# Kernel optimization log

Measured on AMD Instinct MI355X. Metric: run time of the kernel, lower is better.

The kernel has to match this reference:

```python
import jax
import jax.numpy as jnp
from jax import lax
import numpy as np

D_MODEL = 1024
BATCH = 32
SEQ = 256
DEPTH = 2
DEC_BATCH = 2
DEC_SEQ = 2048
PAST_LEN = 512

GRID_W = 64
N_BRANCH = 4
BRANCH_W = 256
MLA_HEADS = 4
MLA_Q_LORA = 256
MLA_KV_LORA = 128
MLA_NOPE = 64
MLA_ROPE = 32
MLA_V = 64
MLA_SCALE = (MLA_NOPE + MLA_ROPE) ** -0.5
FNET_GROUPS = 4
FNET_CH = BRANCH_W // FNET_GROUPS
GLA_HEADS = 4
GLA_DK = 32
GLA_DV = 64
GLA_GATE_RANK = 16
GLA_TAU = 16.0
GLA_CHUNK = 64
SWA_HEADS = 4
SWA_KV_HEADS = 2
SWA_GROUP = SWA_HEADS // SWA_KV_HEADS
SWA_HEAD_DIM = 64
SWA_WINDOW = 128
SWA_SCALE = SWA_HEAD_DIM ** -0.5
ATTN_BLOCK = 128
PEER_HEADS = 8
PEER_N_KEYS = 128
PEER_N_EXPERTS = PEER_N_KEYS * PEER_N_KEYS
PEER_KEY_DIM = 256
PEER_HALF = PEER_KEY_DIM // 2
PEER_TOPK = 16
PEER_TOKEN_BLOCK = 128

ROPE_THETA = 10000.0
NORM_EPS = 1e-6
DEEPNORM_ALPHA = (2.0 * DEPTH) ** 0.25
DEEPNORM_BETA = (8.0 * DEPTH) ** -0.25

IN_SPLITS = (
    ('mla_q', MLA_Q_LORA),
    ('mla_kv', MLA_KV_LORA + MLA_ROPE),
    ('fnet', BRANCH_W),
    ('gla_q', GLA_HEADS * GLA_DK),
    ('gla_k', GLA_HEADS * GLA_DK),
    ('gla_v', GLA_HEADS * GLA_DV),
    ('gla_g', BRANCH_W),
    ('gla_af', GLA_GATE_RANK),
    ('gla_ab', GLA_GATE_RANK),
    ('swa_q', SWA_HEADS * SWA_HEAD_DIM),
    ('swa_k', SWA_KV_HEADS * SWA_HEAD_DIM),
    ('swa_v', SWA_KV_HEADS * SWA_HEAD_DIM),
    ('gates', N_BRANCH * D_MODEL),
)
IN_NAMES = tuple(n for n, _ in IN_SPLITS)
IN_OFFSETS = tuple(int(o) for o in np.cumsum([w for _, w in IN_SPLITS])[:-1])
IN_WIDTH = int(sum(w for _, w in IN_SPLITS))


def layer_norm(x, g=None, b=None):
    xf = x.astype(jnp.float32)
    mu = jnp.mean(xf, -1, keepdims=True)
    var = jnp.mean(jnp.square(xf - mu), -1, keepdims=True)
    y = (xf - mu) * lax.rsqrt(var + NORM_EPS)
    if g is not None:
        y = y * g.astype(jnp.float32) + b.astype(jnp.float32)
    return y.astype(x.dtype)


def rms_norm(x, g):
    xf = x.astype(jnp.float32)
    y = xf * lax.rsqrt(jnp.mean(xf * xf, -1, keepdims=True) + NORM_EPS) * g.astype(jnp.float32)
    return y.astype(x.dtype)


def axial_rope(x):
    n = x.shape[-2]
    half = x.shape[-1] // 2
    t = jnp.arange(n)
    rows = (t // GRID_W).astype(jnp.float32)
    cols = (t % GRID_W).astype(jnp.float32)
    freqs = ROPE_THETA ** (-jnp.arange(0, half, 2, dtype=jnp.float32) / half)

    def rot(xa, pos):
        ang = pos[:, None] * freqs[None, :]
        cos, sin = jnp.cos(ang), jnp.sin(ang)
        x1, x2 = xa[..., :half // 2], xa[..., half // 2:]
        return jnp.concatenate([x1 * cos - x2 * sin, x2 * cos + x1 * sin], -1)

    xf = x.astype(jnp.float32)
    return jnp.concatenate([rot(xf[..., :half], rows), rot(xf[..., half:], cols)], -1).astype(x.dtype)


def softmax_with_sink(s, sink):
    if sink is None:
        return jax.nn.softmax(s, -1)
    s_all = jnp.concatenate([s, jnp.broadcast_to(sink, s[..., :1].shape)], -1)
    return jax.nn.softmax(s_all, -1)[..., :-1]


def dense_attention(q, k, v, scale, sink=None):
    b, hk, g, sq, dk = q.shape
    nb = sq // ATTN_BLOCK
    qb = jnp.moveaxis(q.reshape(b, hk, g, nb, ATTN_BLOCK, dk), 3, 0)
    sink_b = None if sink is None else sink.astype(jnp.float32)[None, :, :, None, None]

    def one_block(qi):
        s = jnp.einsum('bhgqd,bhkd->bhgqk', qi, k, preferred_element_type=jnp.float32) * scale
        p = softmax_with_sink(s, sink_b)
        return jnp.einsum('bhgqk,bhkd->bhgqd', p.astype(v.dtype), v)

    o = lax.map(one_block, qb)
    return jnp.moveaxis(o, 0, 3).reshape(b, hk, g, sq, v.shape[-1])


def windowed_attention(q, k, v, k_ctx, v_ctx, sink):
    b, hk, g, s, dh = q.shape
    blk = SWA_WINDOW
    nb = s // blk
    qb = q.reshape(b, hk, g, nb, blk, dh)

    def band(x):
        xp = jnp.pad(x, ((0, 0), (0, 0), (blk, blk), (0, 0))).reshape(b, hk, nb + 2, blk, x.shape[-1])
        return jnp.concatenate([xp[:, :, :-2], xp[:, :, 1:-1], xp[:, :, 2:]], axis=3)

    kb, vb = band(k), band(v)
    qpos = jnp.arange(nb)[:, None] * blk + jnp.arange(blk)[None, :]
    kpos = (jnp.arange(nb)[:, None] - 1) * blk + jnp.arange(3 * blk)[None, :]
    rel = kpos[:, None, :] - qpos[:, :, None]
    valid = (jnp.abs(rel) <= SWA_WINDOW) & (kpos[:, None, :] >= 0) & (kpos[:, None, :] < s)
    s_band = jnp.einsum('bhgnqd,bhnkd->bhgnqk', qb, kb, preferred_element_type=jnp.float32) * SWA_SCALE
    s_band = jnp.where(valid, s_band, -jnp.inf)
    s_ctx = jnp.einsum('bhgnqd,bhld->bhgnql', qb, k_ctx, preferred_element_type=jnp.float32) * SWA_SCALE
    p = softmax_with_sink(jnp.concatenate([s_band, s_ctx], -1),
                          sink.astype(jnp.float32)[None, :, :, None, None, None])
    p_band, p_ctx = p[..., :3 * blk], p[..., 3 * blk:]
    o = (jnp.einsum('bhgnqk,bhnkd->bhgnqd', p_band.astype(v.dtype), vb)
         + jnp.einsum('bhgnql,bhld->bhgnqd', p_ctx.astype(v.dtype), v_ctx))
    return o.reshape(b, hk, g, s, dh)


def gla_scan(q, k, v, log_a, s0):
    b, s, h, dk = q.shape
    dv = v.shape[-1]
    n = s // GLA_CHUNK
    f32 = jnp.float32
    qc, kc, vc, ac = [t.astype(f32).reshape(b, n, GLA_CHUNK, h, t.shape[-1]) for t in (q, k, v, log_a)]
    cum = jnp.cumsum(ac, axis=2)
    causal = jnp.tril(jnp.ones((GLA_CHUNK, GLA_CHUNK), dtype=bool))
    decay = jnp.exp(jnp.minimum(cum[:, :, :, None] - cum[:, :, None, :], 0.0))
    att = jnp.sum(qc[:, :, :, None] * kc[:, :, None, :] * decay, -1)
    att = jnp.where(causal[:, :, None], att, 0.0)
    o_intra = jnp.einsum('bntsh,bnshv->bnthv', att, vc)
    last = cum[:, :, -1:]
    u = jnp.einsum('bnshk,bnshv->bnhkv', kc * jnp.exp(last - cum), vc)
    g = jnp.exp(last[:, :, 0])

    def step(state, xs):
        g_n, u_n = xs
        return g_n[..., None] * state + u_n, state

    s_final, s_in = lax.scan(step, s0.astype(f32), (jnp.moveaxis(g, 1, 0), jnp.moveaxis(u, 1, 0)))
    s_in = jnp.moveaxis(s_in, 0, 1)
    o_inter = jnp.einsum('bnthk,bnhkv->bnthv', qc * jnp.exp(cum), s_in)
    return (o_intra + o_inter).reshape(b, s, h, dv).astype(v.dtype), s_final.astype(v.dtype)


def gla_bidirectional(parts, lp, s0_fwd, s0_bwd):
    b, s, _ = parts['gla_q'].shape
    q = parts['gla_q'].reshape(b, s, GLA_HEADS, GLA_DK) * (GLA_DK ** -0.5)
    k = parts['gla_k'].reshape(b, s, GLA_HEADS, GLA_DK)
    v = parts['gla_v'].reshape(b, s, GLA_HEADS, GLA_DV)

    def log_decay(a_low, w2, b2):
        z = (a_low @ w2 + b2).astype(jnp.float32)
        return (jax.nn.log_sigmoid(z) / GLA_TAU).reshape(b, s, GLA_HEADS, GLA_DK)

    la_f = log_decay(parts['gla_af'], lp['w_gla_a_fwd'], lp['b_gla_a_fwd'])
    la_b = log_decay(parts['gla_ab'], lp['w_gla_a_bwd'], lp['b_gla_a_bwd'])
    o_f, s_f = gla_scan(q, k, v, la_f, s0_fwd)
    flip = lambda t: jnp.flip(t, axis=1)
    o_b, s_b = gla_scan(flip(q), flip(k), flip(v), flip(la_b), s0_bwd)
    o = rms_norm(o_f + flip(o_b), lp['gla_norm']).reshape(b, s, BRANCH_W)
    return o * jax.nn.silu(parts['gla_g']), s_f, s_b


def fourier_mix(f):
    b, s, _ = f.shape
    fg = f.astype(jnp.float32).reshape(b, s, FNET_GROUPS, FNET_CH)
    return jnp.fft.fft2(fg, axes=(1, 3), norm='ortho').real.reshape(b, s, BRANCH_W).astype(f.dtype)


def mla_project(parts, lp, positional):
    b, s, _ = parts['mla_q'].shape
    q = (rms_norm(parts['mla_q'], lp['mla_q_norm']) @ lp['w_uq'])
    q = q.reshape(b, s, MLA_HEADS, MLA_NOPE + MLA_ROPE).transpose(0, 2, 1, 3)
    q_nope, q_rope = q[..., :MLA_NOPE], q[..., MLA_NOPE:]
    ckv = rms_norm(parts['mla_kv'][..., :MLA_KV_LORA], lp['mla_kv_norm'])
    k_rope = parts['mla_kv'][..., MLA_KV_LORA:]
    if positional:
        q_rope = axial_rope(q_rope)
        k_rope = axial_rope(k_rope)
    return jnp.concatenate([q_nope, q_rope], -1), ckv, k_rope


def mla_expand(ckv, k_rope, w_ukv):
    b, s, _ = ckv.shape
    kv = (ckv @ w_ukv).reshape(b, s, MLA_HEADS, MLA_NOPE + MLA_V).transpose(0, 2, 1, 3)
    k_nope, v = kv[..., :MLA_NOPE], kv[..., MLA_NOPE:]
    k = jnp.concatenate([k_nope, jnp.broadcast_to(k_rope[:, None], (b, MLA_HEADS, s, MLA_ROPE))], -1)
    return k, v


def mla_attend(q, k, v):
    o = dense_attention(q[:, :, None], k, v, MLA_SCALE)[:, :, 0]
    b, h, s, dv = o.shape
    return o.transpose(0, 2, 1, 3).reshape(b, s, h * dv)


def swa_project(parts, positional):
    b, s, _ = parts['swa_q'].shape
    q = parts['swa_q'].reshape(b, s, SWA_KV_HEADS, SWA_GROUP, SWA_HEAD_DIM).transpose(0, 2, 3, 1, 4)
    k = parts['swa_k'].reshape(b, s, SWA_KV_HEADS, SWA_HEAD_DIM).transpose(0, 2, 1, 3)
    v = parts['swa_v'].reshape(b, s, SWA_KV_HEADS, SWA_HEAD_DIM).transpose(0, 2, 1, 3)
    if positional:
        q = axial_rope(q)
        k = axial_rope(k)
    return q, k, v


def swa_merge_heads(o):
    b, hk, g, s, dh = o.shape
    return o.transpose(0, 3, 1, 2, 4).reshape(b, s, hk * g * dh)


def merge_branches(branches, gates, lp):
    b, s = branches.shape[:2]
    proj = jnp.einsum('bsnc,ncd->bsnd', branches, lp['w_branch'])
    g = jax.nn.sigmoid(gates.reshape(b, s, N_BRANCH, D_MODEL))
    return jnp.sum(g * proj, axis=2) @ lp['w_out']


def context_mixer(u, lp):
# ... rest of the reference not shown
```

## Files before the change

kernel.hip:

```cpp
#include <hip/hip_runtime.h>
#include <hip/hip_cooperative_groups.h>
#include <cstdio>
#include <cstdint>
namespace cg = cooperative_groups;

#ifndef MULTI
#define MULTI 0
#endif

typedef unsigned short bf16_t;
using bf16x8 = __attribute__((ext_vector_type(8))) short;
using f32x4 = __attribute__((ext_vector_type(4))) float;
using u32x4 = __attribute__((ext_vector_type(4))) unsigned int;

#define T_ALL 12288
#define T_CTX 8192
#define NEG_INF (-__builtin_inff())

__device__ __forceinline__ int tidx() {
  int t = threadIdx.x;
  asm volatile("" : "+v"(t));
  return t;
}
__device__ __forceinline__ bf16_t f2bf(float f) {
  unsigned u = __float_as_uint(f);
  u += 0x7fffu + ((u >> 16) & 1u);
  return (bf16_t)(u >> 16);
}
__device__ __forceinline__ float bf2f(bf16_t b) { return __uint_as_float(((unsigned)b) << 16); }
__device__ __forceinline__ float wsum_shfl(float v) {
#pragma unroll
  for (int o = 32; o; o >>= 1) v += __shfl_xor(v, o);
  return v;
}
#define DPP_F(old, src, ctrl, rm) __int_as_float(__builtin_amdgcn_update_dpp(__float_as_int(old), __float_as_int(src), ctrl, rm, 0xf, false))
__device__ __forceinline__ float wsum(float v) {
  v += DPP_F(v, v, 0xB1, 0xf);
  v += DPP_F(v, v, 0x4E, 0xf);
  v += DPP_F(v, v, 0x141, 0xf);
  v += DPP_F(v, v, 0x140, 0xf);
  v += DPP_F(0.f, v, 0x142, 0xa);
  v += DPP_F(0.f, v, 0x143, 0xc);
  return __int_as_float(__builtin_amdgcn_readlane(__float_as_int(v), 63));
}
__device__ __forceinline__ float wmax(float v) {
  v = fmaxf(v, DPP_F(v, v, 0xB1, 0xf));
  v = fmaxf(v, DPP_F(v, v, 0x4E, 0xf));
  v = fmaxf(v, DPP_F(v, v, 0x141, 0xf));
  v = fmaxf(v, DPP_F(v, v, 0x140, 0xf));
  v = fmaxf(v, DPP_F(v, v, 0x142, 0xa));
  v = fmaxf(v, DPP_F(v, v, 0x143, 0xc));
  return __int_as_float(__builtin_amdgcn_readlane(__float_as_int(v), 63));
}
__device__ __forceinline__ float siluf(float x) { return x * __builtin_amdgcn_rcpf(1.f + __expf(-x)); }
__device__ __forceinline__ float sigmf(float x) { return __builtin_amdgcn_rcpf(1.f + __expf(-x)); }
__device__ __forceinline__ float logsigf(float z) { return fminf(z, 0.f) - log1pf(__expf(-fabsf(z))); }
__device__ __forceinline__ int cond_row(int g) { return g < T_CTX ? 0 : 1 + ((g - T_CTX) >> 11); }

struct P {
  const float *x_prompt, *x_sample, *c, *cache_ckv, *cache_krope, *cache_swa_k, *cache_swa_v, *state_gla, *c_ctx,
      *w_ada, *b_ada, *w_in, *mla_q_norm, *w_uq, *mla_kv_norm, *w_ukv, *w_gla_a_fwd, *b_gla_a_fwd, *w_gla_a_bwd,
      *b_gla_a_bwd, *gla_norm, *swa_sink, *w_branch, *w_out, *ln1_g, *ln1_b, *ln2_g, *ln2_b, *w_peer_q, *peer_keys,
      *peer_u, *peer_v;
  float* out;
  char* ws;
};

constexpr size_t OFF_Wt_in = 0ull;
constexpr size_t OFF_Wt_uq = OFF_Wt_in + (((2ull * 6144 * 1024 * 2) + 255ull) & ~255ull);
constexpr size_t OFF_Wt_ukv = OFF_Wt_uq + (((2ull * 384 * 256 * 2) + 255ull) & ~255ull);
constexpr size_t OFF_Wt_br = OFF_Wt_ukv + (((2ull * 512 * 128 * 2) + 255ull) & ~255ull);
constexpr size_t OFF_Wt_out = OFF_Wt_br + (((8ull * 1024 * 256 * 2) + 255ull) & ~255ull);
constexpr size_t OFF_Wt_pq = OFF_Wt_out + (((2ull * 1024 * 1024 * 2) + 255ull) & ~255ull);
constexpr size_t OFF_keysbf = OFF_Wt_pq + (((2ull * 2048 * 1024 * 2) + 255ull) & ~255ull);
constexpr size_t OFF_Cch = OFF_keysbf + (((2ull * 16 * 128 * 128 * 2) + 255ull) & ~255ull);
constexpr size_t OFF_A256 = OFF_Cch + (((128ull * 64 * 2) + 255ull) & ~255ull);
constexpr size_t OFF_A2048 = OFF_A256 + (((256ull * 512 * 2) + 255ull) & ~255ull);
constexpr size_t OFF_mada = OFF_A2048 + (((2048ull * 4096 * 2) + 255ull) & ~255ull);
constexpr size_t OFF_xbuf = OFF_mada + (((2ull * 3 * 6144 * 4) + 255ull) & ~255ull);
constexpr size_t OFF_u = OFF_xbuf + 256ull;
constexpr size_t OFF_hbuf = OFF_u + (((12288ull * 1024 * 2) + 255ull) & ~255ull);
constexpr size_t OFF_gates = OFF_hbuf + (((12288ull * 1984 * 4) + 255ull) & ~255ull);
constexpr size_t OFF_qn = OFF_gates + (((12288ull * 4096 * 2) + 255ull) & ~255ull);
constexpr size_t OFF_ckv_all = OFF_qn + (((12288ull * 256 * 2) + 255ull) & ~255ull);
constexpr size_t OFF_Qa = OFF_ckv_all + (((13312ull * 128 * 2) + 255ull) & ~255ull);
constexpr size_t OFF_Ka_ctx = OFF_Qa + (((12288ull * 384 * 2) + 255ull) & ~255ull);
constexpr size_t OFF_Ka_lat = OFF_Ka_ctx + (((32ull * 4 * 256 * 96 * 2) + 255ull) & ~255ull);
constexpr size_t OFF_Va_ctx = OFF_Ka_lat + (((2ull * 4 * 2560 * 96 * 2) + 255ull) & ~255ull);
constexpr size_t OFF_Va_lat = OFF_Va_ctx + (((32ull * 4 * 256 * 64 * 2) + 255ull) & ~255ull);
constexpr size_t OFF_Qd = OFF_Va_lat + (((2ull * 4 * 2560 * 64 * 2) + 255ull) & ~255ull);
constexpr size_t OFF_Kd_ctx = OFF_Qd + (((12288ull * 256 * 2) + 255ull) & ~255ull);
constexpr size_t OFF_Kd_lat = OFF_Kd_ctx + (((32ull * 2 * 256 * 64 * 2) + 255ull) & ~255ull);
constexpr size_t OFF_Vd_ctx = OFF_Kd_lat + (((2ull * 2 * 2560 * 64 * 2) + 255ull) & ~255ull);
constexpr size_t OFF_Vd_lat = OFF_Vd_ctx + (((32ull * 2 * 256 * 64 * 2) + 255ull) & ~255ull);
constexpr size_t OFF_fnet = OFF_Vd_lat + (((2ull * 2 * 2560 * 64 * 2) + 255ull) & ~255ull);
constexpr size_t OFF_Yt_ctx = OFF_fnet + (((12288ull * 256 * 2) + 255ull) & ~255ull);
constexpr size_t OFF_Yt_lat = OFF_Yt_ctx + (((32ull * 256 * 512 * 2) + 255ull) & ~255ull);
constexpr size_t OFF_br = OFF_Yt_lat + (((2ull * 256 * 4096 * 2) + 255ull) & ~255ull);
constexpr size_t OFF_un = OFF_br + (((12288ull * 1024 * 2) + 255ull) & ~255ull);
constexpr size_t OFF_sin_ = OFF_un + (((1536ull * 2048 * 4) + 255ull) & ~255ull);
constexpr size_t OFF_gn = OFF_sin_ + (((1536ull * 2048 * 4) + 255ull) & ~255ull);
constexpr size_t OFF_pidx = OFF_gn + (((1536ull * 32 * 4) + 255ull) & ~255ull);
constexpr size_t OFF_pw = OFF_pidx + (((12288ull * 128 * 4) + 255ull) & ~255ull);
constexpr size_t OFF_bar = OFF_pw + (((12288ull * 128 * 4) + 255ull) & ~255ull);
constexpr size_t WS_TOTAL_OLD = OFF_pw + (((12288ull * 128 * 4) + 255ull) & ~255ull);
constexpr size_t OFF_tabU = OFF_bar + 16384ull;
constexpr size_t OFF_tabV = OFF_tabU + 2ull * 16384 * 1024;
constexpr size_t WS_TOTAL = OFF_tabV + 2ull * 16384 * 1024;
#define W_tabU ((unsigned char*)(p.ws + OFF_tabU))
#define W_tabV ((unsigned char*)(p.ws + OFF_tabV))
#define W_Wt_in ((bf16_t*)(p.ws + OFF_Wt_in))
#define W_Wt_uq ((bf16_t*)(p.ws + OFF_Wt_uq))
#define W_Wt_ukv ((bf16_t*)(p.ws + OFF_Wt_ukv))
#define W_Wt_br ((bf16_t*)(p.ws + OFF_Wt_br))
#define W_Wt_out ((bf16_t*)(p.ws + OFF_Wt_out))
#define W_Wt_pq ((bf16_t*)(p.ws + OFF_Wt_pq))
#define W_keysbf ((bf16_t*)(p.ws + OFF_keysbf))
#define W_Cch ((bf16_t*)(p.ws + OFF_Cch))
#define W_A256 ((bf16_t*)(p.ws + OFF_A256))
#define W_A2048 ((bf16_t*)(p.ws + OFF_A2048))
#define W_mada ((float*)(p.ws + OFF_mada))
#define W_xbuf ((float*)(p.ws + OFF_xbuf))
#define W_u ((bf16_t*)(p.ws + OFF_u))
#define W_hbuf ((float*)(p.ws + OFF_hbuf))
#define W_gates ((bf16_t*)(p.ws + OFF_gates))
#define W_qn ((bf16_t*)(p.ws + OFF_qn))
#define W_ckv_all ((bf16_t*)(p.ws + OFF_ckv_all))
#define W_Qa ((bf16_t*)(p.ws + OFF_Qa))
#define W_Ka_ctx ((bf16_t*)(p.ws + OFF_Ka_ctx))
#define W_Ka_lat ((bf16_t*)(p.ws + OFF_Ka_lat))
#define W_Va_ctx ((bf16_t*)(p.ws + OFF_Va_ctx))
#define W_Va_lat ((bf16_t*)(p.ws + OFF_Va_lat))
#define W_Qd ((bf16_t*)(p.ws + OFF_Qd))
#define W_Kd_ctx ((bf16_t*)(p.ws + OFF_Kd_ctx))
#define W_Kd_lat ((bf16_t*)(p.ws + OFF_Kd_lat))
#define W_Vd_ctx ((bf16_t*)(p.ws + OFF_Vd_ctx))
#define W_Vd_lat ((bf16_t*)(p.ws + OFF_Vd_lat))
#define W_fnet ((bf16_t*)(p.ws + OFF_fnet))
#define W_Yt_ctx ((bf16_t*)(p.ws + OFF_Yt_ctx))
#define W_Yt_lat ((bf16_t*)(p.ws + OFF_Yt_lat))
#define W_br ((bf16_t*)(p.ws + OFF_br))
#define W_un ((float*)(p.ws + OFF_un))
#define W_sin_ ((float*)(p.ws + OFF_sin_))
#define W_gn ((float*)(p.ws + OFF_gn))
#define W_pidx ((int*)(p.ws + OFF_pidx))
#define W_pw ((float*)(p.ws + OFF_pw))

#define GB_LD 72
#define G_LOAD(RA, RB, KOFF)                                                         \
  _Pragma("unroll") for (int i = 0; i < 4; i++) {                                    \
    int c = tid + i * 256, r = c >> 3, cc = (c & 7) * 8;                             \
    RA[i] = *(const u32x4*)(A + (size_t)r * lda + (KOFF) + cc);                      \
    if (i < NJ) RB[i] = *(const u32x4*)(B + (size_t)r * ldb + (KOFF) + cc);          \
  }
#define G_STORE(RA, RB)                                                              \
  _Pragma("unroll") for (int i = 0; i < 4; i++) {                                    \
    int c = tid + i * 256, r = c >> 3, cc = (c & 7) * 8;                             \
    *(u32x4*)(sa + r * GB_LD + cc) = RA[i];                                          \
    if (i < NJ) *(u32x4*)(sb + r * GB_LD + cc) = RB[i];                              \
  }
#define G_COMPUTE()                                                                  \
  _Pragma("unroll") for (int ks = 0; ks < 2; ks++) {                                 \
    bf16x8 af[4], bfr[NJ];                                                           \
    _Pragma("unroll") for (int i = 0; i < 4; i++)                                    \
      af[i] = *(const bf16x8*)(sa + (wm * 64 + i * 16 + l15) * GB_LD + ks * 32 + l4 * 8); \
    _Pragma("unroll") for (int j = 0; j < NJ; j++)                                   \
      bfr[j] = *(const bf16x8*)(sb + (wn * NJ * 16 + j * 16 + l15) * GB_LD + ks * 32 + l4 * 8); \
    _Pragma("unroll") for (int i = 0; i < 4; i++)                                    \
    _Pragma("unroll") for (int j = 0; j < NJ; j++)                                   \
      acc[i][j] = __builtin_amdgcn_mfma_f32_16x16x32_bf16(af[i], bfr[j], acc[i][j], 0, 0, 0); \
  }
template <int NJ>
__device__ __forceinline__ void gemm_core_t(f32x4 (&acc)[4][NJ], const bf16_t* __restrict__ A, int lda,
                                            const bf16_t* __restrict__ B, int ldb, int K, char* smem) {
  bf16_t* sa = (bf16_t*)smem;
  bf16_t* sb = sa + 128 * GB_LD;
  const int tid = tidx(), lane = tid & 63, w = tid >> 6, wm = w >> 1, wn = w & 1;
  const int l15 = lane & 15, l4 = lane >> 4;
  u32x4 ra0[4], rb0[NJ], ra1[4], rb1[NJ];
  G_LOAD(ra0, rb0, 0);
  if (K > 64) { G_LOAD(ra1, rb1, 64); }
  for (int k0 = 0; k0 < K; k0 += 128) {
    __syncthreads();
    G_STORE(ra0, rb0);
    __syncthreads();
    if (k0 + 128 < K) { G_LOAD(ra0, rb0, k0 + 128); }
    G_COMPUTE();
    if (k0 + 64 < K) {
      __syncthreads();
      G_STORE(ra1, rb1);
      __syncthreads();
      if (k0 + 192 < K) { G_LOAD(ra1, rb1, k0 + 192); }
      G_COMPUTE();
    }
  }
}
#define gemm_core gemm_core_t<4>
#define ZERO_ACC_N(acc, NJ)                                        \
  _Pragma("unroll") for (int i_ = 0; i_ < 4; i_++)                 \
  _Pragma("unroll") for (int j_ = 0; j_ < NJ; j_++) { acc[i_][j_] = f32x4{0.f, 0.f, 0.f, 0.f}; }
#define ZERO_ACC(acc) ZERO_ACC_N(acc, 4)
#define EPI_LOOP_N(acc, m0, n0, NJ, ...)                                                   \
  {                                                                                        \
    const int lane_ = tidx() & 63, w_ = tidx() >> 6, wm_ = w_ >> 1, wn_ = w_ & 1; \
    _Pragma("unroll") for (int i_ = 0; i_ < 4; i_++)                                       \
    _Pragma("unroll") for (int j_ = 0; j_ < NJ; j_++)                                      \
    _Pragma("unroll") for (int r_ = 0; r_ < 4; r_++) {                                     \
      const int m = (m0) + wm_ * 64 + i_ * 16 + (lane_ >> 4) * 4 + r_;                     \
      const int n = (n0) + wn_ * (NJ * 16) + j_ * 16 + (lane_ & 15);                       \
      float v = acc[i_][j_][r_];                                                           \
      __VA_ARGS__                                                                          \
    }                                                                                      \
  }
#define EPI_LOOP(acc, m0, n0, ...) EPI_LOOP_N(acc, m0, n0, 4, __VA_ARGS__)
#define EPI4_LOOP(acc, c0, t0, ...)                                                        \
  {                                                                                        \
    const int lane_ = tidx() & 63, w_ = tidx() >> 6, wm_ = w_ >> 1, wn_ = w_ & 1;           \
    _Pragma("unroll") for (int i_ = 0; i_ < 4; i_++)                                       \
    _Pragma("unroll") for (int j_ = 0; j_ < 4; j_++) {                                     \
      const int col = (c0) + wm_ * 64 + i_ * 16 + (lane_ >> 4) * 4;                        \
      const int tok = (t0) + wn_ * 64 + j_ * 16 + (lane_ & 15);                            \
      const f32x4 v4 = acc[i_][j_];                                                        \
      __VA_ARGS__                                                                          \
    }                                                                                      \
  }

__device__ __forceinline__ void transpose_tile(const float* __restrict__ src, int K, int N, bf16_t* __restrict__ dst, int tile, int ntn,
                               float* sm, int ldd = 0) {
  if (ldd == 0) ldd = K;
  int kt = tile / ntn, nt = tile % ntn, k0 = kt * 64, n0 = nt * 64;
  int tx = tidx() & 63, ty = tidx() >> 6;
  __syncthreads();
  for (int i = 0; i < 16; i++) {
    int k = i * 4 + ty, n = n0 + tx;
    sm[k * 65 + tx] = (n < N) ? src[(size_t)(k0 + k) * N + n] : 0.f;
  }
  __syncthreads();
  for (int i = 0; i < 16; i++) {
    int n = i * 4 + ty;
    dst[(size_t)(n0 + n) * ldd + k0 + tx] = f2bf(sm[tx * 65 + n]);
  }
}

__device__ __forceinline__ void ada_item(const P& p, int item, float* sm) {
  int l = item / 24, cgp = item % 24;
  int lane = tidx() & 63, w = tidx() >> 6;
  const float* W = p.w_ada + (size_t)l * 1024 * 6144 + cgp * 256 + lane * 4;
  float4 a0 = {0, 0, 0, 0}, a1 = {0, 0, 0, 0}, a2 = {0, 0, 0, 0};
#pragma unroll 16
  for (int k = w * 256; k < (w + 1) * 256; k++) {
    float4 wv = *(const float4*)(W + (size_t)k * 6144);
    float c0 = siluf(p.c_ctx[k]), c1 = siluf(p.c[k]), c2 = siluf(p.c[1024 + k]);
    a0.x += c0 * wv.x; a0.y += c0 * wv.y; a0.z += c0 * wv.z; a0.w += c0 * wv.w;
    a1.x += c1 * wv.x; a1.y += c1 * wv.y; a1.z += c1 * wv.z; a1.w += c1 * wv.w;
    a2.x += c2 * wv.x; a2.y += c2 * wv.y; a2.z += c2 * wv.z; a2.w += c2 * wv.w;
  }
  __syncthreads();
  *(float4*)(sm + (w * 3 + 0) * 256 + lane * 4) = a0;
  *(float4*)(sm + (w * 3 + 1) * 256 + lane * 4) = a1;
  *(float4*)(sm + (w * 3 + 2) * 256 + lane * 4) = a2;
  __syncthreads();
  for (int o = tidx(); o < 768; o += 256) {
    int r = o >> 8, col = o & 255;
    float s = sm[(0 * 3 + r) * 256 + col] + sm[(1 * 3 + r) * 256 + col] + sm[(2 * 3 + r) * 256 + col] +
              sm[(3 * 3 + r) * 256 + col];
    W_mada[(l * 3 + r) * 6144 + cgp * 256 + col] = s + p.b_ada[l * 6144 + cgp * 256 + col];
  }
}

__device__ __forceinline__ void dft_seq_fill(bf16_t* dst, int S, int item) {
  float inv = rsqrtf((float)S);
  size_t base = (size_t)item * 2048;
  for (int e = 0; e < 8; e++) {
    size_t idx = base + e * 256 + tidx();
    int k = (int)(idx / (2 * S)), col = (int)(idx % (2 * S));
    int s = col < S ? col : col - S;
    int mm = (k * s) & (S - 1);
    float rev = (float)mm / (float)S;
    float v = col < S ? __builtin_amdgcn_cosf(rev) : -__builtin_amdgcn_sinf(rev);
    dst[idx] = f2bf(v * inv);
  }
}

#define PEER_U_SCALE 64.f
#define PEER_V_SCALE 16.f
__device__ __forceinline__ void tab_convert_item(const P& p, int item) {
  int l = item >> 12, isv = (item >> 11) & 1, sub = item & 2047;
  const float* src = (isv ? p.peer_v : p.peer_u) + (size_t)l * 16384 * 1024 + (size_t)sub * 8192;
  unsigned char* dst = (isv ? W_tabV : W_tabU) + (size_t)l * 16384 * 1024 + (size_t)sub * 8192;
  const float sc = isv ? PEER_V_SCALE : PEER_U_SCALE;
  int tid = tidx();
  float4 tt[8];
#pragma unroll
  for (int e = 0; e < 8; e++) tt[e] = *(const float4*)(src + (e * 256 + tid) * 4);
#pragma unroll
  for (int e = 0; e < 8; e++) {
    float4 t = tt[e];
    int pk = __builtin_amdgcn_cvt_pk_fp8_f32(t.x * sc, t.y * sc, 0, false);
    pk = __builtin_amdgcn_cvt_pk_fp8_f32(t.z * sc, t.w * sc, pk, true);
    *(int*)(dst + (e * 256 + tid) * 4) = pk;
  }
}

__device__ __forceinline__ void phase_prep(const P& p, char* smem) {
  float* sm = (float*)smem;
  const int nb = gridDim.x;
  const int J_ADA = 48;
  const int J_IN = 2 * 16 * 96;
  const int J_UQ = 2 * 4 * 6;
  const int J_UKV = 2 * 2 * 8;
  const int J_BR = 2 * 4 * 4 * 16;
  const int J_OUT = 2 * 16 * 16;
  const int J_PQ = 2 * 16 * 32;
  const int J_KEYS = 256;
  const int J_CCH = 4;
  const int J_A256 = 64;
  const int J_A2048 = 4096;
  const int J_TAB = 8192;
  const int total = J_ADA + J_IN + J_UQ + J_UKV + J_BR + J_OUT + J_PQ + J_KEYS + J_CCH + J_A256 + J_A2048 + J_TAB;
  const bool ada_split = nb >= 4 * J_ADA;
  const int it_start = ada_split ? ((int)blockIdx.x < J_ADA ? (int)blockIdx.x : J_ADA + ((int)blockIdx.x - J_ADA)) : (int)blockIdx.x;
  const int it_step = ada_split ? ((int)blockIdx.x < J_ADA ? total : nb - J_ADA) : nb;
  for (int it0 = it_start; it0 < total; it0 += it_step) {
    int it = it0;
    if (it < J_ADA) { ada_item(p, it, sm); continue; }
    it -= J_ADA;
    if (it < J_IN) { int l = it / 1536, t = it % 1536; transpose_tile(p.w_in + (size_t)l * 1024 * 6080, 1024, 6080, W_Wt_in + (size_t)l * 6144 * 1024, t, 96, sm); continue; }
    it -= J_IN;
    if (it < J_UQ) { int l = it / 24, t = it % 24; transpose_tile(p.w_uq + (size_t)l * 256 * 384, 256, 384, W_Wt_uq + (size_t)l * 384 * 256, t, 6, sm); continue; }
    it -= J_UQ;
    if (it < J_UKV) { int l = it / 16, t = it % 16; transpose_tile(p.w_ukv + (size_t)l * 128 * 512, 128, 512, W_Wt_ukv + (size_t)l * 512 * 128, t, 8, sm); continue; }
    it -= J_UKV;
    if (it < J_BR) { int lb = it / 64, t = it % 64; transpose_tile(p.w_branch + (size_t)lb * 256 * 1024, 256, 1024, W_Wt_br + (size_t)(lb >> 2) * 1024 * 1024 + (lb & 3) * 256, t, 16, sm, 1024); continue; }
    it -= J_BR;
    if (it < J_OUT) { int l = it / 256, t = it % 256; transpose_tile(p.w_out + (size_t)l * 1024 * 1024, 1024, 1024, W_Wt_out + (size_t)l * 1024 * 1024, t, 16, sm); continue; }
    it -= J_OUT;
    if (it < J_PQ) { int l = it / 512, t = it % 512; transpose_tile(p.w_peer_q + (size_t)l * 1024 * 2048, 1024, 2048, W_Wt_pq + (size_t)l * 2048 * 1024, t, 32, sm); continue; }
    it -= J_PQ;
    if (it < J_KEYS) {
      size_t base = (size_t)it * 2048;
      float kv_[8];
#pragma unroll
      for (int e = 0; e < 8; e++) kv_[e] = p.peer_keys[base + e * 256 + tidx()];
#pragma unroll
      for (int e = 0; e < 8; e++) W_keysbf[base + e * 256 + tidx()] = f2bf(kv_[e]);
      continue;
    }
    it -= J_KEYS;
    if (it < J_CCH) {
      for (int e = 0; e < 8; e++) {
        int idx = it * 2048 + e * 256 + tidx();
        int n = idx >> 6, c = idx & 63;
        int j = n & 63;
        float rev = (float)((j * c) & 63) / 64.f;
        float v = n < 64 ? __builtin_amdgcn_cosf(rev) : __builtin_amdgcn_sinf(rev);
        W_Cch[idx] = f2bf(v * 0.125f);
      }
      continue;
    }
    it -= J_CCH;
    if (it < J_A256) { dft_seq_fill(W_A256, 256, it); continue; }
    it -= J_A256;
    if (it < J_A2048) { dft_seq_fill(W_A2048, 2048, it); continue; }
    it -= J_A2048;
    tab_convert_item(p, it);
  }
}

__device__ __forceinline__ void load_row16(const float* row, int lane, float (&v)[16]) {
#pragma unroll
  for (int q = 0; q < 4; q++) {
    float4 t = *(const float4*)(row + q * 256 + lane * 4);
    v[q * 4 + 0] = t.x; v[q * 4 + 1] = t.y; v[q * 4 + 2] = t.z; v[q * 4 + 3] = t.w;
  }
}
__device__ __forceinline__ void store_row16(float* row, int lane, const float (&v)[16]) {
#pragma unroll
  for (int q = 0; q < 4; q++) *(float4*)(row + q * 256 + lane * 4) = float4{v[q * 4], v[q * 4 + 1], v[q * 4 + 2], v[q * 4 + 3]};
}
__device__ __forceinline__ void ln16(float (&v)[16]) {
  float s = 0;
#pragma unroll
  for (int i = 0; i < 16; i++) s += v[i];
  s = wsum(s);
  float mu = s * (1.f / 1024.f);
  float q = 0;
#pragma unroll
  for (int i = 0; i < 16; i++) { v[i] -= mu; q += v[i] * v[i]; }
  q = wsum(q);
  float rs = rsqrtf(q * (1.f / 1024.f) + 1e-6f);
#pragma unroll
  for (int i = 0; i < 16; i++) v[i] *= rs;
}
__device__ __forceinline__ void modulate_store(const float (&v)[16], const float* sh, const float* sc, bf16_t* dst, int lane) {
#pragma unroll
  for (int q = 0; q < 4; q++) {
    float4 a = *(const float4*)(sc + q * 256 + lane * 4);
    float4 b = *(const float4*)(sh + q * 256 + lane * 4);
    ushort4 o;
    o.x = f2bf(v[q * 4 + 0] * (1.f + a.x) + b.x);
    o.y = f2bf(v[q * 4 + 1] * (1.f + a.y) + b.y);
    o.z = f2bf(v[q * 4 + 2] * (1.f + a.z) + b.z);
    o.w = f2bf(v[q * 4 + 3] * (1.f + a.w) + b.w);
    *(ushort4*)(dst + q * 256 + lane * 4) = o;
  }
}
__device__ __forceinline__ void affine16(float (&v)[16], const float* g, const float* b, int lane) {
#pragma unroll
  for (int q = 0; q < 4; q++) {
    float4 a = *(const float4*)(g + q * 256 + lane * 4);
    float4 c = *(const float4*)(b + q * 256 + lane * 4);
    v[q * 4 + 0] = v[q * 4 + 0] * a.x + c.x;
    v[q * 4 + 1] = v[q * 4 + 1] * a.y + c.y;
    v[q * 4 + 2] = v[q * 4 + 2] * a.z + c.z;
    v[q * 4 + 3] = v[q * 4 + 3] * a.w + c.w;
  }
}
__device__ __forceinline__ const float* x_in_row(const P& p, int l, int g) {
  if (l == 0) return g < T_CTX ? p.x_prompt + (size_t)g * 1024 : p.x_sample + (size_t)(g - T_CTX) * 1024;
  return p.out + (size_t)g * 1024;
}
__device__ __forceinline__ float* x_out_row(const P& p, int l, int g) {
  return p.out + (size_t)g * 1024;
}

__device__ __forceinline__ void phase_ln0(const P& p) {
  int lane = tidx() & 63, w = tidx() >> 6;
  for (int it = blockIdx.x; it < T_ALL / 4; it += gridDim.x) {
    int g = it * 4 + w;
    float v[16];
    load_row16(x_in_row(p, 0, g), lane, v);
    ln16(v);
    const float* m = W_mada + (0 * 3 + cond_row(g)) * 6144;
    modulate_store(v, m, m + 1024, W_u + (size_t)g * 1024, lane);
  }
}

__device__ __forceinline__ void phase_win(const P& p, int l, char* smem) {
  const bf16_t* Wt = W_Wt_in + (size_t)l * 6144 * 1024;
  for (int tile = blockIdx.x; tile < 96 * 48; tile += gridDim.x) {
    int mt = tile / 48, nt = tile % 48, m0 = mt * 128, n0 = nt * 128;
    f32x4 acc[4][4];
    ZERO_ACC(acc);
    gemm_core(acc, Wt + (size_t)n0 * 1024, 1024, W_u + (size_t)m0 * 1024, 1024, 1024, smem);
    EPI4_LOOP(acc, n0, m0, {
      if (col < 1984) *(float4*)(W_hbuf + (size_t)tok * 1984 + col) = float4{v4[0], v4[1], v4[2], v4[3]};
      else if (col < 6080) {
        ushort4 o_; o_.x = f2bf(sigmf(v4[0])); o_.y = f2bf(sigmf(v4[1])); o_.z = f2bf(sigmf(v4[2])); o_.w = f2bf(sigmf(v4[3]));
        *(ushort4*)(W_gates + (size_t)tok * 4096 + (col - 1984)) = o_;
      }
    });
  }
}

__device__ __forceinline__ void rope_cs(float pos, int i, float inv_hp, float& cs, float& sn) {
  float freq = exp2f(-(float)i * inv_hp * 13.287712379549449f);
  float a = pos * freq;
  sn = __sinf(a);
  cs = __cosf(a);
}

__device__ __forceinline__ void phase_post(const P& p, int l) {
  int lane = tidx() & 63, w = tidx() >> 6;
  for (int it = blockIdx.x; it < 13312 / 4; it += gridDim.x) {
    int g = it * 4 + w;
    if (g < T_ALL) {
      const bool lat = g >= T_CTX;
      int b, s;
      if (!lat) { b = g >> 8; s = g & 255; } else { b = (g - T_CTX) >> 11; s = (g - T_CTX) & 2047; }
      const float* h = W_hbuf + (size_t)g * 1984;
      const float prow = (float)(s >> 6), pcol = (float)(s & 63);
      const float4 pl_q = *(const float4*)(h + lane * 4);
      const float2 pl_c = *(const float2*)(h + 256 + lane * 2);
      const float pl_kr1 = h[384 + ((lane >> 3) & 1) * 16 + (lane & 7)], pl_kr2 = h[384 + ((lane >> 3) & 1) * 16 + 8 + (lane & 7)];
      const float4 pl_f = *(const float4*)(h + 416 + lane * 4);
      float pl_sq1[2], pl_sq2[2];
#pragma unroll
      for (int jj = 0; jj < 2; jj++) {
        int pi = lane + 64 * jj, hq = pi >> 5, pp = (pi >> 4) & 1, i = pi & 15;
        pl_sq1[jj] = h[1472 + hq * 64 + pp * 32 + i]; pl_sq2[jj] = h[1472 + hq * 64 + pp * 32 + 16 + i];
      }
      const float pl_sk1 = h[1728 + (lane >> 5) * 64 + ((lane >> 4) & 1) * 32 + (lane & 15)];
      const float pl_sk2 = h[1728 + (lane >> 5) * 64 + ((lane >> 4) & 1) * 32 + 16 + (lane & 15)];
      const float2 pl_v = *(const float2*)(h + 1856 + lane * 2);
      {
        float4 t = pl_q;
        float ss = wsum(t.x * t.x + t.y * t.y + t.z * t.z + t.w * t.w);
        float rs = rsqrtf(ss * (1.f / 256.f) + 1e-6f);
        float4 gq = *(const float4*)(p.mla_q_norm + l * 256 + lane * 4);
        ushort4 o;
        o.x = f2bf(t.x * rs * gq.x); o.y = f2bf(t.y * rs * gq.y); o.z = f2bf(t.z * rs * gq.z); o.w = f2bf(t.w * rs * gq.w);
        *(ushort4*)(W_qn + (size_t)g * 256 + lane * 4) = o;
      }
      {
        float2 t = pl_c;
        float ss = wsum(t.x * t.x + t.y * t.y);
        float rs = rsqrtf(ss * (1.f / 128.f) + 1e-6f);
        float2 gk = *(const float2*)(p.mla_kv_norm + l * 128 + lane * 2);
        float v0 = t.x * rs * gk.x, v1 = t.y * rs * gk.y;
        ushort2 o; o.x = f2bf(v0); o.y = f2bf(v1);
        *(ushort2*)(W_ckv_all + (size_t)g * 128 + lane * 2) = o;
        if (!lat) *(float2*)(p.out + 12582912 + ((size_t)((b * 2 + l) * 256 + s)) * 128 + lane * 2) = float2{v0, v1};
      }
      if (lane < 16) {
        int pp = lane >> 3, i = lane & 7;
        float x1 = pl_kr1, x2 = pl_kr2;
        float o1 = x1, o2 = x2;
        if (lat) {
          float cs, sn;
          rope_cs(pp ? pcol : prow, i, 0.125f, cs, sn);
          o1 = x1 * cs - x2 * sn; o2 = x2 * cs + x1 * sn;
        } else {
          float* ok = p.out + 14680064 + ((size_t)((b * 2 + l) * 256 + s)) * 32 + pp * 16 + i;
          ok[0] = o1; ok[8] = o2;
        }
        bf16_t b1 = f2bf(o1), b2 = f2bf(o2);
        for (int hh = 0; hh < 4; hh++) {
          bf16_t* kd = lat ? W_Ka_lat + ((size_t)((b * 4 + hh) * 2560 + 512 + s)) * 96 : W_Ka_ctx + ((size_t)((b * 4 + hh) * 256 + s)) * 96;
          kd[64 + pp * 16 + i] = b1; kd[64 + pp * 16 + 8 + i] = b2;
        }
      }
      {
        float4 t = pl_f;
        ushort4 o; o.x = f2bf(t.x); o.y = f2bf(t.y); o.z = f2bf(t.z); o.w = f2bf(t.w);
        *(ushort4*)(W_fnet + (size_t)g * 256 + lane * 4) = o;
      }
#pragma unroll
      for (int jj = 0; jj < 2; jj++) {
        int pi = lane + 64 * jj, hq = pi >> 5, pp = (pi >> 4) & 1, i = pi & 15;
        float x1 = pl_sq1[jj], x2 = pl_sq2[jj];
        float o1 = x1, o2 = x2;
        if (lat) {
          float cs, sn;
          rope_cs(pp ? pcol : prow, i, 0.0625f, cs, sn);
// ... 898 lines not shown
          dots(ra, e0);
          if (e0 + 16 < 128) ldrows(ra, tu, e0 + 16);
          dots(rb, e0 + 8);
        }
      }
      float d0 = dv0 * (1.f / PEER_U_SCALE), d1 = dv1 * (1.f / PEER_U_SCALE);
      float a0 = 0.5f * d0 * (1.f + erff(d0 * 0.7071067811865476f));
      float a1 = 0.5f * d1 * (1.f + erff(d1 * 0.7071067811865476f));
      scoef[lane] = pwt[lane] * a0 * (1.f / PEER_V_SCALE);
      scoef[64 + lane] = pwt[64 + lane] * a1 * (1.f / PEER_V_SCALE);
    }
    __builtin_amdgcn_s_waitcnt(0xc07f);
    __builtin_amdgcn_wave_barrier();
    for (int t = 0; t < nc; t++) {
      const int g = ((int)blockIdx.x + (c0 + t) * nb) * 4 + w;
      const float* scoef = scoef_w + t * 128;
      const int pi0 = W_pidx[(size_t)g * 128 + lane], pi1 = W_pidx[(size_t)g * 128 + 64 + lane];
      auto ldrows = [&](u32x4 (&r)[8], const unsigned char* tab, int e0) {
#pragma unroll
        for (int k = 0; k < 8; k++) {
          int e = e0 + k;
          int idx = __builtin_amdgcn_readlane(e < 64 ? pi0 : pi1, e & 63);
          r[k] = *(const u32x4*)(tab + (size_t)idx * 1024);
        }
      };
      float o[16];
#pragma unroll
      for (int j = 0; j < 16; j++) o[j] = 0.f;
      auto accum = [&](const u32x4 (&r)[8], int e0) {
#pragma unroll
        for (int k = 0; k < 8; k++) {
          float cf = scoef[e0 + k];
          float f[16];
          unpack16(r[k], f);
#pragma unroll
          for (int j = 0; j < 16; j++) o[j] += cf * f[j];
        }
      };
      {
        u32x4 ra[8], rb[8];
        ldrows(ra, tv, 0);
#pragma unroll 1
        for (int e0 = 0; e0 < 128; e0 += 16) {
          ldrows(rb, tv, e0 + 8);
          accum(ra, e0);
          if (e0 + 16 < 128) ldrows(ra, tv, e0 + 16);
          accum(rb, e0 + 8);
        }
      }
      float* xr = x_out_row(p, l, g) + lane * 16;
      const float* m = W_mada + (l * 3 + cond_row(g)) * 6144 + lane * 16;
      float x1[16];
#pragma unroll
      for (int q = 0; q < 4; q++) {
        float4 xv = *(const float4*)(xr + q * 4);
        float4 g2 = *(const float4*)(m + 5120 + q * 4);
        x1[q * 4 + 0] = 1.4142135623730951f * xv.x + g2.x * o[q * 4 + 0];
        x1[q * 4 + 1] = 1.4142135623730951f * xv.y + g2.y * o[q * 4 + 1];
        x1[q * 4 + 2] = 1.4142135623730951f * xv.z + g2.z * o[q * 4 + 2];
        x1[q * 4 + 3] = 1.4142135623730951f * xv.w + g2.w * o[q * 4 + 3];
      }
      ln16(x1);
#pragma unroll
      for (int q = 0; q < 4; q++) {
        float4 a = *(const float4*)(p.ln2_g + l * 1024 + lane * 16 + q * 4);
        float4 c = *(const float4*)(p.ln2_b + l * 1024 + lane * 16 + q * 4);
        x1[q * 4 + 0] = x1[q * 4 + 0] * a.x + c.x; x1[q * 4 + 1] = x1[q * 4 + 1] * a.y + c.y;
        x1[q * 4 + 2] = x1[q * 4 + 2] * a.z + c.z; x1[q * 4 + 3] = x1[q * 4 + 3] * a.w + c.w;
        *(float4*)(xr + q * 4) = float4{x1[q * 4], x1[q * 4 + 1], x1[q * 4 + 2], x1[q * 4 + 3]};
      }
      if (l == 0) {
        ln16(x1);
        const float* m1 = W_mada + (1 * 3 + cond_row(g)) * 6144 + lane * 16;
#pragma unroll
        for (int q = 0; q < 4; q++) {
          float4 a = *(const float4*)(m1 + 1024 + q * 4);
          float4 b = *(const float4*)(m1 + q * 4);
          ushort4 ov;
          ov.x = f2bf(x1[q * 4 + 0] * (1.f + a.x) + b.x);
          ov.y = f2bf(x1[q * 4 + 1] * (1.f + a.y) + b.y);
          ov.z = f2bf(x1[q * 4 + 2] * (1.f + a.z) + b.z);
          ov.w = f2bf(x1[q * 4 + 3] * (1.f + a.w) + b.w);
          *(ushort4*)(W_u + (size_t)g * 1024 + lane * 16 + q * 4) = ov;
        }
      }
    }
  }
}

#define N_PHASES 28
__device__ __forceinline__ void run_phase(const P& p, int ph, char* smem) {
#ifdef ONLYQ
  { int l = ph & 1; if (ONLYQ == -1) { phase_prep(p, smem); return; } if (ONLYQ == -2) { phase_ln0(p); return; }
    switch (ONLYQ) { case 0: phase_win(p, l, smem); break; case 1: phase_post(p, l); break; case 2: phase_small_gemms(p, l, smem); break; case 3: phase_mixers(p, l, smem); break; case 4: phase_gla_scan(p, l); break; case 5: phase_gla_out(p, l, smem); break; case 6: phase_merge(p, l, smem); break; case 7: phase_wout(p, l, smem); break; case 8: phase_ln_mid(p, l); break; case 9: phase_pq(p, l, smem); break; case 10: phase_scores(p, l, smem); break; case 11: phase_topk(p, l); break; case 12: phase_peer(p, l, smem); break; } return; }
#endif
  if (ph == 0) { phase_prep(p, smem); return; }
  if (ph == 1) { phase_ln0(p); return; }
  int l = (ph - 2) / 13, q = (ph - 2) % 13;
#ifdef EXCL
  if (q == EXCL) return;
#endif
  switch (q) {
    case 0: phase_win(p, l, smem); break;
    case 1: phase_post(p, l); break;
    case 2: phase_small_gemms(p, l, smem); break;
    case 3: phase_mixers(p, l, smem); break;
    case 4: phase_gla_scan(p, l); break;
    case 5: phase_gla_out(p, l, smem); break;
    case 6: phase_merge(p, l, smem); break;
    case 7: phase_wout(p, l, smem); break;
    case 8: phase_ln_mid(p, l); break;
    case 9: phase_pq(p, l, smem); break;
    case 10: phase_scores(p, l, smem); break;
    case 11: phase_topk(p, l); break;
    case 12: phase_peer(p, l, smem); break;
  }
}

#define XB_TMO      128
#define XB_XCNT(j)  (256  + 64 * (j))
#define XB_XSUB(j)  (1280 + 64 * (j))
#define XB_XGEN(j)  (2304 + 64 * (j))
#define XB_TOP      3328
#define XB_TOPGEN   3392
#define XCD_BAR_WORDS 3456
#define XB_SPIN_CAP (1u << 18)
#define LAS __attribute__((address_space(3)))

__device__ __forceinline__ unsigned xb_ld(unsigned* p)              { return __hip_atomic_load(p, __ATOMIC_RELAXED, __HIP_MEMORY_SCOPE_AGENT); }
__device__ __forceinline__ unsigned xb_add(unsigned* p, unsigned v) { return __hip_atomic_fetch_add(p, v, __ATOMIC_RELAXED, __HIP_MEMORY_SCOPE_AGENT); }
__device__ __forceinline__ unsigned xb_xcc_id() { return (unsigned)__builtin_amdgcn_s_getreg((3 << 11) | 20) & 0xFu; }
#define XB_SPIN(cond, bar) do { unsigned _sp = 0; while (cond) { __builtin_amdgcn_s_sleep(1); \
    if ((++_sp & 255u) == 0u) { if (xb_ld(&(bar)[XB_TMO])) break; if (_sp > XB_SPIN_CAP) { atomicAdd(&(bar)[XB_TMO], 1u); break; } } } } while (0)

struct XcdBarrier {
    unsigned* bar; unsigned x;
    volatile LAS unsigned* st;
};

__device__ __forceinline__ XcdBarrier xcd_barrier_post(unsigned* bar, volatile LAS unsigned* st) {
    XcdBarrier b; b.bar = bar; b.x = xb_xcc_id(); b.st = st;
    if (threadIdx.x == 0) (void)xb_add(&bar[XB_XCNT(b.x)], 1u);
    return b;
}
__device__ __forceinline__ void xcd_barrier_complete(unsigned* bar, unsigned x, unsigned& nloc, unsigned& nx) {
    const unsigned G = gridDim.x * gridDim.y * gridDim.z;
    unsigned sum, cnt, mine, sp = 0u;
    for (;;) {
        sum = 0u; cnt = 0u; mine = 0u;
#pragma unroll
        for (unsigned j = 0; j < 16; ++j) { const unsigned c = xb_ld(&bar[XB_XCNT(j)]); sum += c; cnt += (c > 0u) ? 1u : 0u; mine = (j == x) ? c : mine; }
        if (sum == G) break;
        __builtin_amdgcn_s_sleep(1);
        if ((++sp & 255u) == 0u) { if (xb_ld(&bar[XB_TMO])) break; if (sp > XB_SPIN_CAP) { atomicAdd(&bar[XB_TMO], 1u); break; } }
    }
    nloc = mine > 0u ? mine : 1u; nx = cnt > 0u ? cnt : 1u;
}

__device__ __forceinline__ void xcd_barrier(const XcdBarrier& b) {
    asm volatile("s_waitcnt vmcnt(0)" ::: "memory");
    __syncthreads();
    if (threadIdx.x == 0) {
        unsigned* bar = b.bar;
        __builtin_amdgcn_s_waitcnt(0);
        unsigned nloc = b.st[0], nx = b.st[1];
        if (nloc == 0u) { xcd_barrier_complete(bar, b.x, nloc, nx); b.st[0] = nloc; b.st[1] = nx; }
// ... 80 lines not shown
```

Baseline: 2.644 ms.

## Compute input-projection gate columns with FP8 MFMA GEMM

Result: faster. 2.566 ms (-3.0%).

```diff
diff --git a/kernel.hip b/kernel.hip
--- a/kernel.hip
+++ b/kernel.hip
@@ -106,7 +106,12 @@
 constexpr size_t WS_TOTAL_OLD = OFF_pw + (((12288ull * 128 * 4) + 255ull) & ~255ull);
 constexpr size_t OFF_tabU = OFF_bar + 16384ull;
 constexpr size_t OFF_tabV = OFF_tabU + 2ull * 16384 * 1024;
-constexpr size_t WS_TOTAL = OFF_tabV + 2ull * 16384 * 1024;
+constexpr size_t OFF_u8 = OFF_tabV + 2ull * 16384 * 1024;
+constexpr size_t OFF_win8 = OFF_u8 + 12288ull * 1024;
+constexpr size_t WS_TOTAL = OFF_win8 + 2ull * 4096 * 1024;
+static_assert(WS_TOTAL <= 536870912ull, "workspace budget");
+#define W_u8 ((unsigned char*)(p.ws + OFF_u8))
+#define W_win8 ((unsigned char*)(p.ws + OFF_win8))
 #define W_tabU ((unsigned char*)(p.ws + OFF_tabU))
 #define W_tabV ((unsigned char*)(p.ws + OFF_tabV))
 #define W_Wt_in ((bf16_t*)(p.ws + OFF_Wt_in))
@@ -196,6 +201,49 @@
   }
 }
 #define gemm_core gemm_core_t<4>
+using i64x2 = __attribute__((ext_vector_type(2))) long;
+__device__ __forceinline__ int pack_fp8x4(float a, float b, float c, float d) {
+  int pk = __builtin_amdgcn_cvt_pk_fp8_f32(a, b, 0, false);
+  return __builtin_amdgcn_cvt_pk_fp8_f32(c, d, pk, true);
+}
+__device__ __forceinline__ void gemm_core8(f32x4 (&acc)[4][4], const bf16_t* __restrict__ A, int lda,
+                                           const bf16_t* __restrict__ B, int ldb, int K, char* smem) {
+  constexpr int NJ = 4;
+  bf16_t* sa = (bf16_t*)smem;
+  bf16_t* sb = sa + 128 * GB_LD;
+  const int tid = tidx(), lane = tid & 63, w = tid >> 6, wm = w >> 1, wn = w & 1;
+  const int l15 = lane & 15, l4 = lane >> 4;
+  u32x4 ra0[4], rb0[NJ], ra1[4], rb1[NJ];
+  G_LOAD(ra0, rb0, 0);
+  if (K > 64) { G_LOAD(ra1, rb1, 64); }
+#define G_COMPUTE8()                                                                                   \
+  _Pragma("unroll") for (int ks = 0; ks < 2; ks++) {                                                   \
+    i64x2 af[4], bfr[4];                                                                               \
+    _Pragma("unroll") for (int i = 0; i < 4; i++)                                                      \
+      af[i] = *(const i64x2*)(sa + (wm * 64 + i * 16 + l15) * GB_LD + ks * 32 + l4 * 8);               \
+    _Pragma("unroll") for (int j = 0; j < 4; j++)                                                      \
+      bfr[j] = *(const i64x2*)(sb + (wn * 64 + j * 16 + l15) * GB_LD + ks * 32 + l4 * 8);              \
+    _Pragma("unroll") for (int i = 0; i < 4; i++)                                                      \
+    _Pragma("unroll") for (int j = 0; j < 4; j++) {                                                    \
+      acc[i][j] = __builtin_amdgcn_mfma_f32_16x16x32_fp8_fp8(af[i].x, bfr[j].x, acc[i][j], 0, 0, 0);   \
+      acc[i][j] = __builtin_amdgcn_mfma_f32_16x16x32_fp8_fp8(af[i].y, bfr[j].y, acc[i][j], 0, 0, 0);   \
+    }                                                                                                  \
+  }
+  for (int k0 = 0; k0 < K; k0 += 128) {
+    __syncthreads();
+    G_STORE(ra0, rb0);
+    __syncthreads();
+    if (k0 + 128 < K) { G_LOAD(ra0, rb0, k0 + 128); }
+    G_COMPUTE8();
+    if (k0 + 64 < K) {
+      __syncthreads();
+      G_STORE(ra1, rb1);
+      __syncthreads();
+      if (k0 + 192 < K) { G_LOAD(ra1, rb1, k0 + 192); }
+      G_COMPUTE8();
+    }
+  }
+}
 #define ZERO_ACC_N(acc, NJ)                                        \
   _Pragma("unroll") for (int i_ = 0; i_ < 4; i_++)                 \
   _Pragma("unroll") for (int j_ = 0; j_ < NJ; j_++) { acc[i_][j_] = f32x4{0.f, 0.f, 0.f, 0.f}; }
@@ -242,6 +290,22 @@
   }
 }
 
+__device__ __forceinline__ void transpose_tile8(const float* __restrict__ src, unsigned char* __restrict__ dst, int tile, float* sm) {
+  int kt = tile >> 6, nt = tile & 63, k0 = kt * 64, n0 = nt * 64;
+  int tx = tidx() & 63, ty = tidx() >> 6;
+  __syncthreads();
+  for (int i = 0; i < 16; i++) {
+    int k = i * 4 + ty, n = 2048 + n0 + tx;
+    sm[k * 65 + tx] = (n < 6080) ? src[(size_t)(k0 + k) * 6080 + n] : 0.f;
+  }
+  __syncthreads();
+  for (int i = 0; i < 16; i++) {
+    int n = i * 4 + ty;
+    float v = sm[tx * 65 + n] * 64.f;
+    dst[(size_t)(n0 + n) * 1024 + k0 + tx] = (unsigned char)(__builtin_amdgcn_cvt_pk_fp8_f32(v, v, 0, false) & 0xff);
+  }
+}
+
 __device__ __forceinline__ void ada_item(const P& p, int item, float* sm) {
   int l = item / 24, cgp = item % 24;
   int lane = tidx() & 63, w = tidx() >> 6;
@@ -306,7 +370,8 @@
   float* sm = (float*)smem;
   const int nb = gridDim.x;
   const int J_ADA = 48;
-  const int J_IN = 2 * 16 * 96;
+  const int J_IN = 2 * 16 * 32;
+  const int J_IN8 = 2 * 16 * 64;
   const int J_UQ = 2 * 4 * 6;
   const int J_UKV = 2 * 2 * 8;
   const int J_BR = 2 * 4 * 4 * 16;
@@ -317,7 +382,7 @@
   const int J_A256 = 64;
   const int J_A2048 = 4096;
   const int J_TAB = 8192;
-  const int total = J_ADA + J_IN + J_UQ + J_UKV + J_BR + J_OUT + J_PQ + J_KEYS + J_CCH + J_A256 + J_A2048 + J_TAB;
+  const int total = J_ADA + J_IN + J_IN8 + J_UQ + J_UKV + J_BR + J_OUT + J_PQ + J_KEYS + J_CCH + J_A256 + J_A2048 + J_TAB;
   const bool ada_split = nb >= 4 * J_ADA;
   const int it_start = ada_split ? ((int)blockIdx.x < J_ADA ? (int)blockIdx.x : J_ADA + ((int)blockIdx.x - J_ADA)) : (int)blockIdx.x;
   const int it_step = ada_split ? ((int)blockIdx.x < J_ADA ? total : nb - J_ADA) : nb;
@@ -325,8 +390,10 @@
     int it = it0;
     if (it < J_ADA) { ada_item(p, it, sm); continue; }
     it -= J_ADA;
-    if (it < J_IN) { int l = it / 1536, t = it % 1536; transpose_tile(p.w_in + (size_t)l * 1024 * 6080, 1024, 6080, W_Wt_in + (size_t)l * 6144 * 1024, t, 96, sm); continue; }
+    if (it < J_IN) { int l = it / 512, t = it % 512; transpose_tile(p.w_in + (size_t)l * 1024 * 6080, 1024, 6080, W_Wt_in + (size_t)l * 6144 * 1024, t, 32, sm); continue; }
     it -= J_IN;
+    if (it < J_IN8) { int l = it / 1024, t = it % 1024; transpose_tile8(p.w_in + (size_t)l * 1024 * 6080, W_win8 + (size_t)l * 4096 * 1024, t, sm); continue; }
+    it -= J_IN8;
     if (it < J_UQ) { int l = it / 24, t = it % 24; transpose_tile(p.w_uq + (size_t)l * 256 * 384, 256, 384, W_Wt_uq + (size_t)l * 384 * 256, t, 6, sm); continue; }
     it -= J_UQ;
     if (it < J_UKV) { int l = it / 16, t = it % 16; transpose_tile(p.w_ukv + (size_t)l * 128 * 512, 128, 512, W_Wt_ukv + (size_t)l * 512 * 128, t, 8, sm); continue; }
@@ -392,7 +459,7 @@
 #pragma unroll
   for (int i = 0; i < 16; i++) v[i] *= rs;
 }
-__device__ __forceinline__ void modulate_store(const float (&v)[16], const float* sh, const float* sc, bf16_t* dst, int lane) {
+__device__ __forceinline__ void modulate_store(const float (&v)[16], const float* sh, const float* sc, bf16_t* dst, int lane, unsigned char* dst8 = nullptr) {
 #pragma unroll
   for (int q = 0; q < 4; q++) {
     float4 a = *(const float4*)(sc + q * 256 + lane * 4);
@@ -403,6 +470,8 @@
     o.z = f2bf(v[q * 4 + 2] * (1.f + a.z) + b.z);
     o.w = f2bf(v[q * 4 + 3] * (1.f + a.w) + b.w);
     *(ushort4*)(dst + q * 256 + lane * 4) = o;
+    if (dst8) *(int*)(dst8 + q * 256 + lane * 4) = pack_fp8x4(v[q * 4 + 0] * (1.f + a.x) + b.x, v[q * 4 + 1] * (1.f + a.y) + b.y,
+                                                               v[q * 4 + 2] * (1.f + a.z) + b.z, v[q * 4 + 3] * (1.f + a.w) + b.w);
   }
 }
 __device__ __forceinline__ void affine16(float (&v)[16], const float* g, const float* b, int lane) {
@@ -432,24 +501,37 @@
     load_row16(x_in_row(p, 0, g), lane, v);
     ln16(v);
     const float* m = W_mada + (0 * 3 + cond_row(g)) * 6144;
-    modulate_store(v, m, m + 1024, W_u + (size_t)g * 1024, lane);
+    modulate_store(v, m, m + 1024, W_u + (size_t)g * 1024, lane, W_u8 + (size_t)g * 1024);
   }
 }
 
 __device__ __forceinline__ void phase_win(const P& p, int l, char* smem) {
   const bf16_t* Wt = W_Wt_in + (size_t)l * 6144 * 1024;
+  const unsigned char* Wt8 = W_win8 + (size_t)l * 4096 * 1024;
   for (int tile = blockIdx.x; tile < 96 * 48; tile += gridDim.x) {
     int mt = tile / 48, nt = tile % 48, m0 = mt * 128, n0 = nt * 128;
     f32x4 acc[4][4];
     ZERO_ACC(acc);
-    gemm_core(acc, Wt + (size_t)n0 * 1024, 1024, W_u + (size_t)m0 * 1024, 1024, 1024, smem);
-    EPI4_LOOP(acc, n0, m0, {
-      if (col < 1984) *(float4*)(W_hbuf + (size_t)tok * 1984 + col) = float4{v4[0], v4[1], v4[2], v4[3]};
-      else if (col < 6080) {
-        ushort4 o_; o_.x = f2bf(sigmf(v4[0])); o_.y = f2bf(sigmf(v4[1])); o_.z = f2bf(sigmf(v4[2])); o_.w = f2bf(sigmf(v4[3]));
-        *(ushort4*)(W_gates + (size_t)tok * 4096 + (col - 1984)) = o_;
-      }
-    });
+    if (nt < 16) {
+      gemm_core(acc, Wt + (size_t)n0 * 1024, 1024, W_u + (size_t)m0 * 1024, 1024, 1024, smem);
+      EPI4_LOOP(acc, n0, m0, {
+        if (col < 1984) *(float4*)(W_hbuf + (size_t)tok * 1984 + col) = float4{v4[0], v4[1], v4[2], v4[3]};
+        else {
+          ushort4 o_; o_.x = f2bf(sigmf(v4[0])); o_.y = f2bf(sigmf(v4[1])); o_.z = f2bf(sigmf(v4[2])); o_.w = f2bf(sigmf(v4[3]));
+          *(ushort4*)(W_gates + (size_t)tok * 4096 + (col - 1984)) = o_;
+        }
+      });
+    } else {
+      gemm_core8(acc, (const bf16_t*)(Wt8 + (size_t)(n0 - 2048) * 1024), 512, (const bf16_t*)(W_u8 + (size_t)m0 * 1024), 512, 512, smem);
+      EPI4_LOOP(acc, n0, m0, {
+        if (col < 6080) {
+          ushort4 o_;
+          o_.x = f2bf(sigmf(v4[0] * (1.f / 64.f))); o_.y = f2bf(sigmf(v4[1] * (1.f / 64.f)));
+          o_.z = f2bf(sigmf(v4[2] * (1.f / 64.f))); o_.w = f2bf(sigmf(v4[3] * (1.f / 64.f)));
+          *(ushort4*)(W_gates + (size_t)tok * 4096 + (col - 1984)) = o_;
+        }
+      });
+    }
   }
 }
 
@@ -1514,6 +1596,8 @@
           ov.z = f2bf(x1[q * 4 + 2] * (1.f + a.z) + b.z);
           ov.w = f2bf(x1[q * 4 + 3] * (1.f + a.w) + b.w);
           *(ushort4*)(W_u + (size_t)g * 1024 + lane * 16 + q * 4) = ov;
+          *(int*)(W_u8 + (size_t)g * 1024 + lane * 16 + q * 4) = pack_fp8x4(x1[q * 4 + 0] * (1.f + a.x) + b.x, x1[q * 4 + 1] * (1.f + a.y) + b.y,
+                                                                             x1[q * 4 + 2] * (1.f + a.z) + b.z, x1[q * 4 + 3] * (1.f + a.w) + b.w);
         }
       }
     }
```
